# Kernel optimization log

Hardware: AMD Instinct MI355X
Metric: run time of the kernel (lower is better)

The kernel has to match this reference:

```python
import jax, jax.numpy as jnp
from jax import lax
import numpy as np

D_MODEL = 1024
BATCH = 4
SEQ = 8192
DEPTH = 2

HEAD_DIM = 64
H_GDN = (3 * D_MODEL) // (8 * HEAD_DIM)
H_MOBA = D_MODEL // (4 * HEAD_DIM)
H_MLSTM = D_MODEL // HEAD_DIM - H_GDN - H_MOBA
W_GDN = H_GDN * HEAD_DIM
W_MOBA = H_MOBA * HEAD_DIM
W_MLSTM = H_MLSTM * HEAD_DIM
MIX_WIDTH = W_GDN + W_MOBA + W_MLSTM
CONV_WIDTH = 4
GDN_CHUNK = 64
MLSTM_CHUNK = 64
MOBA_BLOCK = 256
MOBA_TOPK = 3
MOBA_Q_BLOCK = 128
D_FF = 2816
N_SUB = 3
ALPHA = (2 * DEPTH) ** 0.25
BETA_INIT = (8 * DEPTH) ** -0.25
ADA_INIT = 0.1
LN_EPS = 1e-5
NORM_EPS = 1e-6

IN_SIZES = [3 * W_GDN, H_GDN, H_GDN, W_GDN,
            3 * W_MOBA,
            2 * W_MLSTM, W_MLSTM, H_MLSTM, H_MLSTM, W_MLSTM]
IN_SPLITS = [int(s) for s in np.cumsum(IN_SIZES)[:-1]]
D_IN = int(sum(IN_SIZES))


def layer_norm(x, g, b):
    xf = x.astype(jnp.float32)
    mu = jnp.mean(xf, -1, keepdims=True)
    var = jnp.mean(jnp.square(xf - mu), -1, keepdims=True)
    return ((xf - mu) * lax.rsqrt(var + LN_EPS) * g + b).astype(x.dtype)


def modulate(x, shift, scale):
    return x * (1 + scale[:, None, :]) + shift[:, None, :]


def swiglu(h, w13, w2):
    a, b = jnp.split(h @ w13, 2, axis=-1)
    return (jax.nn.silu(a) * b) @ w2


def causal_conv_silu(x, w):
    y = lax.conv_general_dilated(x, w[:, None, :], window_strides=(1,), padding=[(CONV_WIDTH - 1, 0)],
                                 dimension_numbers=('NWC', 'WIO', 'NWC'), feature_group_count=x.shape[-1])
    return jax.nn.silu(y)


def split_heads(t):
    b_, t_, w = t.shape
    return t.reshape(b_, t_, w // HEAD_DIM, HEAD_DIM).transpose(0, 2, 1, 3)


def l2norm(x):
    return x * lax.rsqrt(jnp.sum(x * x, -1, keepdims=True) + NORM_EPS)


def to_chunks(a, size):
    b_, h_, t_ = a.shape[:3]
    return jnp.moveaxis(a.reshape(b_, h_, t_ // size, size, *a.shape[3:]), 2, 0)


def from_chunks(a):
    n, b_, h_, l, d = a.shape
    return jnp.moveaxis(a, 0, 2).reshape(b_, h_, n * l, d)


def gated_delta_rule(q, k, v, g, beta):
    b_, h_, t_, dk = q.shape
    dv = v.shape[-1]
    L = GDN_CHUNK
    q = to_chunks(q * dk ** -0.5, L); k = to_chunks(k, L); v = to_chunks(v, L)
    g = to_chunks(g, L); beta = to_chunks(beta, L)
    G = jnp.cumsum(g, axis=-1)
    incl = jnp.tril(jnp.ones((L, L), dtype=bool))
    strict = jnp.tril(jnp.ones((L, L), dtype=bool), -1)
    decay = jnp.exp(jnp.where(incl, G[..., :, None] - G[..., None, :], -jnp.inf))
    kb = k * beta[..., None]
    A = jnp.where(strict, jnp.einsum('nbhid,nbhjd->nbhij', kb, k) * decay, 0.0)
    M = A + jnp.eye(L, dtype=A.dtype)
    u = lax.linalg.triangular_solve(M, v * beta[..., None], left_side=True, lower=True, unit_diagonal=True)
    w = lax.linalg.triangular_solve(M, kb * jnp.exp(G)[..., None], left_side=True, lower=True, unit_diagonal=True)
    attn = jnp.einsum('nbhid,nbhjd->nbhij', q, k) * decay
    q_dec = q * jnp.exp(G)[..., None]
    k_dec = k * jnp.exp(G[..., -1:] - G)[..., None]
    g_last = jnp.exp(G[..., -1])

    def step(S, inp):
        q_i, w_i, u_i, k_i, a_i, gl_i = inp
        v_new = u_i - jnp.einsum('bhld,bhde->bhle', w_i, S)
        o = jnp.einsum('bhld,bhde->bhle', q_i, S) + jnp.einsum('bhls,bhse->bhle', a_i, v_new)
        S = S * gl_i[..., None, None] + jnp.einsum('bhld,bhle->bhde', k_i, v_new)
        return S, o

    S0 = jnp.zeros((b_, h_, dk, dv), q.dtype)
    _, o = lax.scan(step, S0, (q_dec, w, u, k_dec, attn, g_last))
    return from_chunks(o)


def moba_attention(q, k, v):
    b_, h_, t_, d = q.shape
    n_blk = -(-t_ // MOBA_BLOCK)
    top_k = min(MOBA_TOPK, n_blk)
    pad = n_blk * MOBA_BLOCK - t_
    kp = jnp.pad(k, ((0, 0), (0, 0), (0, pad), (0, 0)))
    vp = jnp.pad(v, ((0, 0), (0, 0), (0, pad), (0, 0)))
    k_blk = kp.reshape(b_, h_, n_blk, MOBA_BLOCK, d)
    v_blk = vp.reshape(b_, h_, n_blk, MOBA_BLOCK, d)
    k_mean = jnp.mean(k_blk, axis=3)
    scale = d ** -0.5
    bi = jnp.arange(b_)[:, None, None, None]
    hi = jnp.arange(h_)[None, :, None, None]
    blk_ids = jnp.arange(n_blk)
    n_sel = top_k * MOBA_BLOCK

    def one_block(qb):
        q0 = qb * MOBA_Q_BLOCK
        own = q0 // MOBA_BLOCK
        qc = lax.dynamic_slice_in_dim(q, q0, MOBA_Q_BLOCK, axis=2)
        gate = jnp.einsum('bhqd,bhnd->bhqn', qc, k_mean)
        gate = jnp.where(blk_ids < own, gate, -jnp.inf)
        _, sel = lax.top_k(gate, top_k)
        sel_ok = jnp.repeat(jnp.arange(top_k) < own, MOBA_BLOCK)
        k_sel = k_blk[bi, hi, sel].reshape(b_, h_, MOBA_Q_BLOCK, n_sel, d)
        v_sel = v_blk[bi, hi, sel].reshape(b_, h_, MOBA_Q_BLOCK, n_sel, d)
        s_sel = jnp.where(sel_ok, jnp.einsum('bhqd,bhqkd->bhqk', qc, k_sel) * scale, -jnp.inf)
        k_own = lax.dynamic_slice_in_dim(kp, own * MOBA_BLOCK, MOBA_BLOCK, axis=2)
        v_own = lax.dynamic_slice_in_dim(vp, own * MOBA_BLOCK, MOBA_BLOCK, axis=2)
        q_pos = q0 + jnp.arange(MOBA_Q_BLOCK)
        k_pos = own * MOBA_BLOCK + jnp.arange(MOBA_BLOCK)
        s_own = jnp.where(k_pos[None, :] <= q_pos[:, None],
                          jnp.einsum('bhqd,bhkd->bhqk', qc, k_own) * scale, -jnp.inf)
        p = jax.nn.softmax(jnp.concatenate([s_sel, s_own], -1).astype(jnp.float32), axis=-1).astype(q.dtype)
        return (jnp.einsum('bhqk,bhqkd->bhqd', p[..., :n_sel], v_sel)
                + jnp.einsum('bhqk,bhkd->bhqd', p[..., n_sel:], v_own))

    out = lax.map(one_block, jnp.arange(t_ // MOBA_Q_BLOCK))
    return from_chunks(out)


def mlstm_chunkwise(q, k, v, i_pre, logf):
    b_, h_, t_, d = q.shape
    L = MLSTM_CHUNK
    q = to_chunks(q, L); k = to_chunks(k * d ** -0.5, L); v = to_chunks(v, L)
    i_pre = to_chunks(i_pre, L); logf = to_chunks(logf, L)
    bcum = jnp.cumsum(logf, axis=-1)
    incl = jnp.tril(jnp.ones((L, L), dtype=bool))
    D = jnp.where(incl, bcum[..., :, None] - bcum[..., None, :] + i_pre[..., None, :], -jnp.inf)
    D_max = jnp.max(D, axis=-1)
    w_end = bcum[..., -1:] - bcum + i_pre
    qk = jnp.einsum('nbhtd,nbhsd->nbhts', q, k)

    def step(carry, inp):
        C, n, m = carry
        q_i, k_i, v_i, b_i, D_i, Dm_i, qk_i, we_i = inp
        inter = b_i + m[..., None]
        m_t = jnp.maximum(inter, Dm_i)
        a_inter = jnp.exp(inter - m_t)
        P = qk_i * jnp.exp(D_i - m_t[..., None])
        num = a_inter[..., None] * jnp.einsum('bhld,bhde->bhle', q_i, C) + jnp.einsum('bhls,bhse->bhle', P, v_i)
        den = a_inter * jnp.einsum('bhld,bhd->bhl', q_i, n) + jnp.sum(P, -1)
        h = num / jnp.maximum(jnp.abs(den), jnp.exp(-m_t))[..., None]
        inter_end = b_i[..., -1] + m
        m_new = jnp.maximum(inter_end, jnp.max(we_i, -1))
        s = jnp.exp(we_i - m_new[..., None])
        decay = jnp.exp(inter_end - m_new)
        C = decay[..., None, None] * C + jnp.einsum('bhl,bhld,bhle->bhde', s, k_i, v_i)
        n = decay[..., None] * n + jnp.einsum('bhl,bhld->bhd', s, k_i)
        return (C, n, m_new), h

    init = (jnp.zeros((b_, h_, d, d), q.dtype), jnp.zeros((b_, h_, d), q.dtype), jnp.zeros((b_, h_), q.dtype))
    _, h = lax.scan(step, init, (q, k, v, bcum, D, D_max, qk, w_end))
    return from_chunks(h)


def token_mixer(h, w_in, w_out, gdn_conv, gdn_a_log, gdn_dt_bias, gdn_norm,
                mlstm_conv, mlstm_i_bias, mlstm_f_bias, mlstm_norm):
    b_, t_, _ = h.shape
    dt = h.dtype
    f32 = jnp.float32
    qkv_a, a_a, b_a, z_a, qkv_b, qk_c, v_c, i_c, f_c, o_c = jnp.split(h @ w_in, IN_SPLITS, axis=-1)
    qa, ka, va = jnp.split(causal_conv_silu(qkv_a, gdn_conv), 3, axis=-1)
    qa = l2norm(split_heads(qa).astype(f32))
    ka = l2norm(split_heads(ka).astype(f32))
    va = split_heads(va).astype(f32)
    g = -jnp.exp(gdn_a_log.astype(f32)) * jax.nn.softplus((a_a + gdn_dt_bias).astype(f32))
    beta = jax.nn.sigmoid(b_a.astype(f32))
    oa = gated_delta_rule(qa, ka, va, g.transpose(0, 2, 1), beta.transpose(0, 2, 1)).transpose(0, 2, 1, 3)
    oa = oa * lax.rsqrt(jnp.mean(oa * oa, -1, keepdims=True) + NORM_EPS) * gdn_norm
    oa = (oa.reshape(b_, t_, W_GDN) * jax.nn.silu(z_a.astype(f32))).astype(dt)
    qb, kb, vb = jnp.split(qkv_b, 3, axis=-1)
    ob = moba_attention(split_heads(qb), split_heads(kb), split_heads(vb))
    ob = ob.transpose(0, 2, 1, 3).reshape(b_, t_, W_MOBA).astype(dt)
    qc, kc = jnp.split(causal_conv_silu(qk_c, mlstm_conv), 2, axis=-1)
    i_pre = (i_c + mlstm_i_bias).astype(f32).transpose(0, 2, 1)
    logf = jax.nn.log_sigmoid((f_c + mlstm_f_bias).astype(f32)).transpose(0, 2, 1)
    hc = mlstm_chunkwise(split_heads(qc).astype(f32), split_heads(kc).astype(f32),
                         split_heads(v_c).astype(f32), i_pre, logf).transpose(0, 2, 1, 3)
    hc = hc * jax.nn.sigmoid(o_c.astype(f32)).reshape(b_, t_, H_MLSTM, HEAD_DIM)
    mu = jnp.mean(hc, -1, keepdims=True)
    var = jnp.mean(jnp.square(hc - mu), -1, keepdims=True)
    hc = (hc - mu) * lax.rsqrt(var + NORM_EPS) * mlstm_norm.reshape(H_MLSTM, HEAD_DIM)
    hc = hc.reshape(b_, t_, W_MLSTM).astype(dt)
    return jnp.concatenate([oa, ob, hc], axis=-1) @ w_out


def setup_inputs(seed: int = 0) -> dict:
    key = jax.random.key(seed)
    ks = jax.random.split(key, 18)
    nrm = lambda k, shape, s: jax.random.normal(k, shape, jnp.float32) * s
    dt_init = jnp.exp(jax.random.uniform(ks[10], (DEPTH, H_GDN), jnp.float32,
                                         float(np.log(1e-3)), float(np.log(1e-1))))
    return {
        "x": nrm(ks[0], (BATCH, SEQ, D_MODEL), 1.0),
        "c": nrm(ks[1], (BATCH, D_MODEL), 1.0),
        "ada_w": nrm(ks[2], (DEPTH, D_MODEL, N_SUB * 3 * D_MODEL), ADA_INIT * D_MODEL ** -0.5),
        "ada_b": nrm(ks[3], (DEPTH, N_SUB * 3 * D_MODEL), 0.01),
        "ffn_w13": nrm(ks[4], (DEPTH, 2, D_MODEL, 2 * D_FF), D_MODEL ** -0.5),
# ... rest of the reference not shown
```

## Files before the change

### kernel.hip

```cpp
#include <hip/hip_runtime.h>
#include <hip/hip_cooperative_groups.h>
#include <cstdio>
namespace cg = cooperative_groups;

typedef unsigned short u16;
using bf16x8 = __attribute__((ext_vector_type(8))) short;
using f32x4  = __attribute__((ext_vector_type(4))) float;
using u32x4  = __attribute__((ext_vector_type(4))) unsigned;

#define NTOK 32768
#define SEQ 8192
#define DM 1024
#define DFF 2816
#define PROJ_LD 3200
#define NT 256
#define SMEM_BYTES 73728
#define ALPHA_F 1.4142135623730951f

#define MiB (1024ull*1024ull)
#define OFF_PROJ   (0ull)
#define OFF_GDNI   (200ull*MiB)
#define OFF_MLI    (320ull*MiB)
#define OFF_WT     (396ull*MiB)
#define OFF_VCT    (439ull*MiB)
// ... 349 lines not shown
#pragma unroll
          for (int j = 0; j < 4; ++j) {
            int row = brow + wr * 64 + m * 16 + fq * 4 + j;
            float a = acc[m][n][j], bv = acc[m][n + 2][j];
            hbuf[(size_t)row * DFF + hid] = f2bf(siluf(a) * bv);
          }
        }
    } else if (MODE == EPI_RES) {
#pragma unroll
      for (int n = 0; n < 4; ++n) {
        int col = bcol + wc * 64 + n * 16 + fr;
        float gate = ea.gs * (1.f + mod_get(p, ea.l, b, ea.sub * 3072 + 2048 + col));
#pragma unroll
        for (int m = 0; m < 4; ++m)
#pragma unroll
          for (int j = 0; j < 4; ++j) {
            int row = brow + wr * 64 + m * 16 + fq * 4 + j;
            size_t idx = (size_t)row * DM + col;
            p.out[idx] = ALPHA_F * ea.xres[idx] + gate * acc[m][n][j];
          }
      }
    } else {
      u16* proj = (u16*)(p.ws + OFF_PROJ);
      if (nt == 31) {
        float* gm = (float*)(p.ws + OFF_GM);
#pragma unroll
        for (int n = 0; n < 4; ++n) {
          int gc = wc * 64 + n * 16 + fr;
#pragma unroll
          for (int m = 0; m < 4; ++m)
#pragma unroll
            for (int j = 0; j < 4; ++j) { int row = brow + wr * 64 + m * 16 + fq * 4 + j; gm[(size_t)row * 128 + gc] = acc[m][n][j]; }
        }
      } else if (nt == 30) {
        float* gates = (float*)(p.ws + OFF_GATES);
#pragma unroll
        for (int n = 0; n < 4; ++n) {
          int gc = wc * 64 + n * 16 + fr;
          if (gc < 24) {
#pragma unroll
            for (int m = 0; m < 4; ++m)
#pragma unroll
              for (int j = 0; j < 4; ++j) { int row = brow + wr * 64 + m * 16 + fq * 4 + j; gates[(size_t)row * 24 + gc] = acc[m][n][j]; }
          }
        }
      } else if ((nt >= 15 && nt <= 17) || nt == 20 || nt == 21) {
        bool isc = nt < 18;
        u16* vt = (u16*)(p.ws + (isc ? OFF_VCT : OFF_VBT));
        int H = isc ? 6 : 4, cb = isc ? 1920 : 2560;
#pragma unroll
        for (int n = 0; n < 4; ++n) {
          int cc = bcol + wc * 64 + n * 16 + fr - cb; int head = cc >> 6, e = cc & 63;
#pragma unroll
          for (int m = 0; m < 4; ++m) {
            int tt = (brow - b * SEQ) + wr * 64 + m * 16 + fq * 4;
            u16 v0 = f2bf(acc[m][n][0]), v1 = f2bf(acc[m][n][1]), v2 = f2bf(acc[m][n][2]), v3 = f2bf(acc[m][n][3]);
            *(uint2*)(vt + ((size_t)(b * H + head) * 64 + e) * SEQ + tt) = make_uint2((unsigned)v0 | ((unsigned)v1 << 16), (unsigned)v2 | ((unsigned)v3 << 16));
          }
        }
      } else {
        int shift = nt < 15 ? 0 : (nt < 20 ? 384 : 640);
#pragma unroll
        for (int n = 0; n < 4; ++n) {
          int pc = bcol + wc * 64 + n * 16 + fr - shift;
#pragma unroll
          for (int m = 0; m < 4; ++m)
#pragma unroll
            for (int j = 0; j < 4; ++j) { int row = brow + wr * 64 + m * 16 + fq * 4 + j; proj[(size_t)row * PROJ_LD + pc] = f2bf(acc[m][n][j]); }
        }
      }
    }
  }
}

__device__ void mchain_item(const Params& p, int l, int bh, unsigned char* smem) {
  int b = bh / 6, h = bh % 6, tid = get_tid();
  float* bLs = (float*)smem; float* mws = bLs + 128;
  const float* gates = (const float*)(p.ws + OFF_GATES);
  __syncthreads();
  if (tid < 128) {
    float ib = p.mlstm_i_bias[l * 6 + h], fb = p.mlstm_f_bias[l * 6 + h];
    float bc = 0.f, mx = -INFINITY;
    size_t row = (size_t)b * SEQ + tid * 64;
    for (int s = 0; s < 64; ++s) {
      float ip = ld_agent(&gates[(row + s) * 24 + 12 + h]) + ib;
      float lf = logsigf(ld_agent(&gates[(row + s) * 24 + 18 + h]) + fb);
      bc += lf; mx = fmaxf(mx, ip - bc);
    }
    bLs[tid] = bc; mws[tid] = bc + mx;
  }
  __syncthreads();
  if (tid == 0) {
    float* mch = (float*)(p.ws + OFF_MCH) + bh * 129;
    float m = 0.f;
    for (int n = 0; n < 128; ++n) { mch[n] = m; m = fmaxf(bLs[n] + m, mws[n]); }
    mch[128] = m;
  }
}

__device__ void kmean_item(const Params& p, int item, unsigned char* smem) {
  int nb = item & 31, bh = item >> 5, b = bh >> 2, h = bh & 3, tid = get_tid();
  float* red = (float*)smem;
  const u16* proj = (const u16*)(p.ws + OFF_PROJ);
  int d = tid & 63, part = tid >> 6;
  float s = 0.f;
  for (int k = 0; k < 64; ++k) s += bf2f(proj[((size_t)b * SEQ + nb * 256 + part * 64 + k) * PROJ_LD + 1920 + h * 64 + d]);
  __syncthreads();
  red[tid] = s;
  __syncthreads();
  if (tid < 64) ((float*)(p.ws + OFF_KMEAN))[(size_t)item * 64 + tid] = (red[tid] + red[64 + tid] + red[128 + tid] + red[192 + tid]) * (1.f / 256.f);
}

__device__ __forceinline__ void conv_silu_tile(const u16* proj, int b, int t0, int pcol, const float* cw, int cwld, int ccol, float* dst, float post) {
  int tid = get_tid(), d = tid & 63, rg = tid >> 6;
  float w0 = cw[ccol + d], w1 = cw[cwld + ccol + d], w2 = cw[2 * cwld + ccol + d], w3 = cw[3 * cwld + ccol + d];
  int tl0 = t0 + rg * 16;
  const u16* base = proj + (size_t)b * SEQ * PROJ_LD + pcol + d;
  float xm3 = (tl0 - 3 >= 0) ? bf2f(base[(size_t)(tl0 - 3) * PROJ_LD]) : 0.f;
  float xm2 = (tl0 - 2 >= 0) ? bf2f(base[(size_t)(tl0 - 2) * PROJ_LD]) : 0.f;
  float xm1 = (tl0 - 1 >= 0) ? bf2f(base[(size_t)(tl0 - 1) * PROJ_LD]) : 0.f;
  float xr[16];
#pragma unroll
  for (int i = 0; i < 16; ++i) xr[i] = bf2f(base[(size_t)(tl0 + i) * PROJ_LD]);
#pragma unroll
  for (int i = 0; i < 16; ++i) {
    float x0 = xr[i];
    float y = w0 * xm3 + w1 * xm2 + w2 * xm1 + w3 * x0;
    dst[(rg * 16 + i) * 65 + d] = siluf(y) * post;
    xm3 = xm2; xm2 = xm1; xm1 = x0;
  }
}

__device__ void gdn_local_item(const Params& p, int l, int item, unsigned char* smem) {
  int n = item & 127, bh = item >> 7, b = bh / 6, h = bh % 6, tid = get_tid();
  float* qs = (float*)smem; float* ks = qs + 64 * 65; float* vs = ks + 64 * 65; float* As = vs + 64 * 65;
  float* Gs = As + 64 * 64; float* betas = Gs + 64; float* eGs = betas + 64;
  const u16* proj = (const u16*)(p.ws + OFF_PROJ);
  const float* gates = (const float*)(p.ws + OFF_GATES);
  u16* outb = (u16*)(p.ws + OFF_GDNI) + (size_t)item * GDNI_STRIDE;
  u16 *w_o = outb, *u_o = outb + 4096, *at_o = outb + 8192, *qd_o = outb + 12288, *kd_o = outb + 16384;
  int t0 = n * 64;
  __syncthreads();
  const float* cw = p.gdn_conv + (size_t)l * 4 * 1152;
  conv_silu_tile(proj, b, t0, h * 64, cw, 1152, h * 64, qs, 1.f);
  conv_silu_tile(proj, b, t0, 384 + h * 64, cw, 1152, 384 + h * 64, ks, 1.f);
  conv_silu_tile(proj, b, t0, 768 + h * 64, cw, 1152, 768 + h * 64, vs, 1.f);
  if (tid < 64) {
    size_t row = (size_t)b * SEQ + t0 + tid;
    float a = ld_agent(&gates[row * 24 + h]), br = ld_agent(&gates[row * 24 + 6 + h]);
    float g = -expf(p.gdn_a_log[l * 6 + h]) * softplusf(a + p.gdn_dt_bias[l * 6 + h]);
    float beta = 1.f / (1.f + expf(-br));
    float G = g;
#pragma unroll
    for (int o = 1; o < 64; o <<= 1) { float t = __shfl_up(G, o); if (tid >= o) G += t; }
    Gs[tid] = G; betas[tid] = beta; eGs[tid] = expf(G);
  }
  __syncthreads();
  {
    int row = tid >> 2, part = tid & 3;
    float sq = 0.f, sk = 0.f;
#pragma unroll
    for (int i = 0; i < 16; ++i) { float a = qs[row * 65 + part * 16 + i], c = ks[row * 65 + part * 16 + i]; sq += a * a; sk += c * c; }
    sq += __shfl_xor(sq, 1); sq += __shfl_xor(sq, 2); sk += __shfl_xor(sk, 1); sk += __shfl_xor(sk, 2);
    float rq = rsqrtf(sq + 1e-6f) * 0.125f, rk = rsqrtf(sk + 1e-6f);
#pragma unroll
    for (int i = 0; i < 16; ++i) { qs[row * 65 + part * 16 + i] *= rq; ks[row * 65 + part * 16 + i] *= rk; }
  }
  __syncthreads();
  {
    int ti = tid >> 4, tj = tid & 15;
    float kk[4][4], qk[4][4];
#pragma unroll
    for (int a = 0; a < 4; ++a)
#pragma unroll
      for (int c = 0; c < 4; ++c) { kk[a][c] = 0.f; qk[a][c] = 0.f; }
    if (tj <= ti) {
      for (int d = 0; d < 64; ++d) {
        float ki[4], qi[4], kj[4];
#pragma unroll
        for (int a = 0; a < 4; ++a) { ki[a] = ks[(ti * 4 + a) * 65 + d]; qi[a] = qs[(ti * 4 + a) * 65 + d]; kj[a] = ks[(tj * 4 + a) * 65 + d]; }
#pragma unroll
        for (int a = 0; a < 4; ++a)
#pragma unroll
          for (int c = 0; c < 4; ++c) { kk[a][c] += ki[a] * kj[c]; qk[a][c] += qi[a] * kj[c]; }
      }
    }
#pragma unroll
    for (int a = 0; a < 4; ++a) {
      int i = ti * 4 + a;
      u16 av[4];
#pragma unroll
      for (int c = 0; c < 4; ++c) {
        int j = tj * 4 + c;
        float dec = (j <= i) ? expf(Gs[i] - Gs[j]) : 0.f;
        As[i * 64 + j] = (j < i) ? betas[i] * kk[a][c] * dec : 0.f;
        av[c] = f2bf((j <= i) ? qk[a][c] * dec : 0.f);
      }
      *(uint2*)(at_o + i * 64 + tj * 4) = make_uint2((unsigned)av[0] | ((unsigned)av[1] << 16), (unsigned)av[2] | ((unsigned)av[3] << 16));
    }
  }
  __syncthreads();
  {
    int d = tid & 63, ig = tid >> 6;
    for (int ii = 0; ii < 16; ++ii) { int i = ig * 16 + ii; qd_o[i * 64 + d] = f2bf(qs[i * 65 + d] * eGs[i]); }
    int li = tid & 63;
    float kd = expf(Gs[63] - Gs[li]);
    for (int dd = 0; dd < 16; ++dd) { int dcol = ig * 16 + dd; kd_o[dcol * 64 + li] = f2bf(ks[li * 65 + dcol] * kd); }
    if (tid == 0) ((float*)(p.ws + OFF_GL))[item] = eGs[63];
  }
  __syncthreads();
  {
    int d = tid & 63, ig = tid >> 6;
    for (int ii = 0; ii < 16; ++ii) { int i = ig * 16 + ii; float bt = betas[i]; vs[i * 65 + d] *= bt; ks[i * 65 + d] *= bt * eGs[i]; }
  }
  __syncthreads();
  {
    int c = tid >> 1, half = tid & 1, cc = c & 63;
    float* buf = (c < 64) ? vs : ks;
    for (int i = 1; i < 64; ++i) {
      float s = 0.f;
      float s1 = 0.f; int j = half;
      for (; j + 2 < i; j += 4) { s += As[i * 64 + j] * buf[j * 65 + cc]; s1 += As[i * 64 + j + 2] * buf[(j + 2) * 65 + cc]; }
      for (; j < i; j += 2) s += As[i * 64 + j] * buf[j * 65 + cc];
      s += s1;
      s += __shfl_xor(s, 1);
      if (half == 0) buf[i * 65 + cc] -= s;
    }
  }
  __syncthreads();
  {
    int d = tid & 63, ig = tid >> 6;
    for (int ii = 0; ii < 16; ++ii) { int i = ig * 16 + ii; u_o[i * 64 + d] = f2bf(vs[i * 65 + d]); w_o[i * 64 + d] = f2bf(ks[i * 65 + d]); }
  }
}

__device__ void gdn_scan_item(const Params& p, int l, int bh, unsigned char* smem) {
  int b = bh / 6, h = bh % 6, tid = get_tid(), wid = tid >> 6, lane = tid & 63, fr = lane & 15, fq = lane >> 4;
  u16* Ws = (u16*)smem; u16* Us = Ws + 64 * 72; u16* ATs = Us + 64 * 72; u16* QDs = ATs + 64 * 72; u16* KDs = QDs + 64 * 72;
  u16* STs = KDs + 64 * 72; u16* VTs = STs + 64 * 72;
  u16* proj = (u16*)(p.ws + OFF_PROJ);
  const u16* gi = (const u16*)(p.ws + OFF_GDNI) + (size_t)bh * 128 * GDNI_STRIDE;
  const float* glast = (const float*)(p.ws + OFF_GL) + bh * 128;
  const float* gnorm = p.gdn_norm + l * 64;
  f32x4 st[4];
#pragma unroll
  for (int i = 0; i < 4; ++i) st[i] = (f32x4){0.f, 0.f, 0.f, 0.f};
  __syncthreads();
  for (int i = tid; i < 64 * 72; i += NT) STs[i] = 0;
  u32x4 pre[10], prb[10];
#pragma unroll
  for (int i = 0; i < 10; ++i) pre[i] = *(const u32x4*)(gi + (size_t)(i * 256 + tid) * 8);
#pragma unroll
  for (int i = 0; i < 10; ++i) { int q = i * 256 + tid; int mat = q >> 9, r = (q >> 3) & 63, c = q & 7; *(u32x4*)(Ws + mat * 64 * 72 + r * 72 + c * 8) = pre[i]; }
  __syncthreads();
  float gn[4];
#pragma unroll
  for (int nt = 0; nt < 4; ++nt) gn[nt] = gnorm[nt * 16 + fr];
  {
    const u16* g1 = gi + (size_t)GDNI_STRIDE;
#pragma unroll
    for (int i = 0; i < 10; ++i) pre[i] = *(const u32x4*)(g1 + (size_t)(i * 256 + tid) * 8);
  }
  auto step = [&](int n, u32x4 (&LD)[10], u32x4 (&WR)[10]) {
    if (n + 2 < 128) {
      const u16* g2 = gi + (size_t)(n + 2) * GDNI_STRIDE;
#pragma unroll
      for (int i = 0; i < 10; ++i) LD[i] = *(const u32x4*)(g2 + (size_t)(i * 256 + tid) * 8);
    }
    float gl = ld_agent(&glast[n]);
    float zr[4][4];
#pragma unroll
    for (int j = 0; j < 4; ++j) {
      size_t row = (size_t)b * SEQ + n * 64 + 16 * wid + fq * 4 + j;
#pragma unroll
      for (int nt = 0; nt < 4; ++nt) zr[j][nt] = bf2f(proj[row * PROJ_LD + 2176 + h * 64 + nt * 16 + fr]);
    }
    f32x4 c1[4];
#pragma unroll
    for (int i = 0; i < 4; ++i) c1[i] = (f32x4){0.f, 0.f, 0.f, 0.f};
#pragma unroll
    for (int ks = 0; ks < 2; ++ks) {
      bf16x8 a = ldfrag72(STs, 16 * wid + fr, ks, fq);
#pragma unroll
      for (int nt = 0; nt < 4; ++nt) c1[nt] = mfma16(a, ldfrag72(Ws, nt * 16 + fr, ks, fq), c1[nt]);
    }
#pragma unroll
    for (int nt = 0; nt < 4; ++nt) {
      int l_ = nt * 16 + fr;
      uint2 u4 = *(const uint2*)(Us + l_ * 72 + 16 * wid + fq * 4);
      u16 uu[4] = {(u16)(u4.x & 0xffffu), (u16)(u4.x >> 16), (u16)(u4.y & 0xffffu), (u16)(u4.y >> 16)};
#pragma unroll
      for (int j = 0; j < 4; ++j) { int e = 16 * wid + fq * 4 + j; VTs[e * 72 + l_] = f2bf(bf2f(uu[j]) - c1[nt][j]); }
    }
    __syncthreads();
    f32x4 o[4];
#pragma unroll
    for (int i = 0; i < 4; ++i) o[i] = (f32x4){0.f, 0.f, 0.f, 0.f};
#pragma unroll
    for (int ks = 0; ks < 2; ++ks) {
      bf16x8 a = ldfrag72(QDs, 16 * wid + fr, ks, fq);
#pragma unroll
      for (int nt = 0; nt < 4; ++nt) o[nt] = mfma16(a, ldfrag72(STs, nt * 16 + fr, ks, fq), o[nt]);
    }
#pragma unroll
    for (int ks = 0; ks < 2; ++ks) {
      bf16x8 a = ldfrag72(ATs, 16 * wid + fr, ks, fq);
#pragma unroll
      for (int nt = 0; nt < 4; ++nt) o[nt] = mfma16(a, ldfrag72(VTs, nt * 16 + fr, ks, fq), o[nt]);
    }
#pragma unroll
    for (int j = 0; j < 4; ++j) {
      float ss = o[0][j] * o[0][j] + o[1][j] * o[1][j] + o[2][j] * o[2][j] + o[3][j] * o[3][j];
      ss = red16_sum(ss);
      float rms = rsqrtf(ss * (1.f / 64.f) + 1e-6f);
      size_t row = (size_t)b * SEQ + n * 64 + 16 * wid + fq * 4 + j;
#pragma unroll
      for (int nt = 0; nt < 4; ++nt) {
        size_t idx = row * PROJ_LD + 2176 + h * 64 + nt * 16 + fr;
        float z = zr[j][nt];
        proj[idx] = f2bf(o[nt][j] * rms * gn[nt] * siluf(z));
      }
    }
#pragma unroll
    for (int nt = 0; nt < 4; ++nt) { st[nt][0] *= gl; st[nt][1] *= gl; st[nt][2] *= gl; st[nt][3] *= gl; }
#pragma unroll
    for (int ks = 0; ks < 2; ++ks) {
      bf16x8 a = ldfrag72(VTs, 16 * wid + fr, ks, fq);
#pragma unroll
      for (int nt = 0; nt < 4; ++nt) st[nt] = mfma16(a, ldfrag72(KDs, nt * 16 + fr, ks, fq), st[nt]);
    }
    __syncthreads();
#pragma unroll
    for (int nt = 0; nt < 4; ++nt)
#pragma unroll
      for (int j = 0; j < 4; ++j) STs[(16 * wid + fq * 4 + j) * 72 + nt * 16 + fr] = f2bf(st[nt][j]);
    if (n + 1 < 128) {
#pragma unroll
      for (int i = 0; i < 10; ++i) { int q = i * 256 + tid; int mat = q >> 9, r = (q >> 3) & 63, c = q & 7; *(u32x4*)(Ws + mat * 64 * 72 + r * 72 + c * 8) = WR[i]; }
    }
    __syncthreads();
  };
  for (int n = 0; n < 128; n += 2) { step(n, prb, pre); step(n + 1, pre, prb); }
}

__device__ void mlstm_local_item(const Params& p, int l, int item, unsigned char* smem) {
  int n = item & 127, bh = item >> 7, b = bh / 6, h = bh % 6, tid = get_tid();
  float* qs = (float*)smem; float* ks = qs + 64 * 65;
  float* bcs = ks + 64 * 65; float* ips = bcs + 64; float* mts = ips + 64; float* sws = mts + 64;
  const u16* proj = (const u16*)(p.ws + OFF_PROJ);
  const float* gates = (const float*)(p.ws + OFF_GATES);
  unsigned char* ob = p.ws + OFF_MLI + (size_t)item * MLI_STRIDE;
  u16 *qc_o = (u16*)ob, *P_o = qc_o + 4096, *sk_o = P_o + 4096;
  float* vec = (float*)(ob + 24576);
  const float* mch = (const float*)(p.ws + OFF_MCH) + bh * 129;
  int t0 = n * 64;
  __syncthreads();
  const float* cw = p.mlstm_conv + (size_t)l * 4 * 768;
  conv_silu_tile(proj, b, t0, 1152 + h * 64, cw, 768, h * 64, qs, 1.f);
  conv_silu_tile(proj, b, t0, 1536 + h * 64, cw, 768, 384 + h * 64, ks, 0.125f);
  if (tid < 64) {
    size_t row = (size_t)b * SEQ + t0 + tid;
    float ip = ld_agent(&gates[row * 24 + 12 + h]) + p.mlstm_i_bias[l * 6 + h];
    float lf = logsigf(ld_agent(&gates[row * 24 + 18 + h]) + p.mlstm_f_bias[l * 6 + h]);
    float bc = lf;
#pragma unroll
    for (int o = 1; o < 64; o <<= 1) { float t = __shfl_up(bc, o); if (tid >= o) bc += t; }
    float pm = ip - bc;
#pragma unroll
    for (int o = 1; o < 64; o <<= 1) { float t = __shfl_up(pm, o); if (tid >= o) pm = fmaxf(pm, t); }
    float m_in = ld_agent(&mch[n]), m_new = ld_agent(&mch[n + 1]);
    float inter = bc + m_in;
    float mt = fmaxf(inter, bc + pm);
    float bL = __shfl(bc, 63);
    float wend = bL - bc + ip;
    bcs[tid] = bc; ips[tid] = ip; mts[tid] = mt; sws[tid] = expf(wend - m_new);
    vec[tid] = expf(inter - mt);
    vec[64 + tid] = expf(-mt);
    if (tid == 0) vec[256] = expf(bL + m_in - m_new);
  }
  __syncthreads();
  {
    int ti = tid >> 4, tj = tid & 15;
    float qk[4][4];
#pragma unroll
    for (int a = 0; a < 4; ++a)
#pragma unroll
      for (int c = 0; c < 4; ++c) qk[a][c] = 0.f;
    if (tj <= ti) {
      for (int d = 0; d < 64; ++d) {
        float qi[4], kj[4];
#pragma unroll
        for (int a = 0; a < 4; ++a) { qi[a] = qs[(ti * 4 + a) * 65 + d]; kj[a] = ks[(tj * 4 + a) * 65 + d]; }
#pragma unroll
        for (int a = 0; a < 4; ++a)
#pragma unroll
          for (int c = 0; c < 4; ++c) qk[a][c] += qi[a] * kj[c];
      }
    }
#pragma unroll
    for (int a = 0; a < 4; ++a) {
      int i = ti * 4 + a;
      u16 pv[4]; float rs = 0.f;
#pragma unroll
      for (int c = 0; c < 4; ++c) {
        int j = tj * 4 + c;
        float pe = (j <= i) ? qk[a][c] * expf(bcs[i] - bcs[j] + ips[j] - mts[i]) : 0.f;
        rs += pe; pv[c] = f2bf(pe);
      }
      *(uint2*)(P_o + i * 64 + tj * 4) = make_uint2((unsigned)pv[0] | ((unsigned)pv[1] << 16), (unsigned)pv[2] | ((unsigned)pv[3] << 16));
      rs = red16_sum(rs);
      if (tj == 0) vec[128 + i] = rs;
    }
  }
  {
    int d = tid & 63, ig = tid >> 6;
    for (int ii = 0; ii < 16; ++ii) { int i = ig * 16 + ii; qc_o[i * 64 + d] = f2bf(qs[i * 65 + d]); }
    int li = tid & 63;
    float sw = sws[li];
    for (int dd = 0; dd < 16; ++dd) { int dcol = ig * 16 + dd; sk_o[dcol * 64 + li] = f2bf(sw * ks[li * 65 + dcol]); }
    if (tid < 64) {
      float s = 0.f;
      for (int i = 0; i < 64; ++i) s += sws[i] * ks[i * 65 + tid];
      vec[192 + tid] = s;
    }
  }
}

__device__ void mlstm_scan_item(const Params& p, int l, int bh, unsigned char* smem) {
  int b = bh / 6, h = bh % 6, tid = get_tid(), wid = tid >> 6, lane = tid & 63, fr = lane & 15, fq = lane >> 4;
  u16* QCs = (u16*)smem; u16* Ps = QCs + 64 * 72; u16* SKs = Ps + 64 * 72; u16* VTs = SKs + 64 * 72; u16* CTs = VTs + 64 * 72;
  float* nvec = (float*)(CTs + 64 * 72); float* qn = nvec + 64; float* vecs = qn + 64;
  u16* proj = (u16*)(p.ws + OFF_PROJ);
  const unsigned char* mi = p.ws + OFF_MLI + (size_t)bh * 128 * MLI_STRIDE;
  const u16* vct = (const u16*)(p.ws + OFF_VCT) + (size_t)bh * 64 * SEQ;
  const float* mnorm = p.mlstm_norm + l * 384 + h * 64;
  f32x4 ct[4];
#pragma unroll
  for (int i = 0; i < 4; ++i) ct[i] = (f32x4){0.f, 0.f, 0.f, 0.f};
  __syncthreads();
  for (int i = tid; i < 64 * 72; i += NT) CTs[i] = 0;
  if (tid < 64) nvec[tid] = 0.f;
  u32x4 pre[8], prb[8]; f32x4 prev = (f32x4){0.f, 0.f, 0.f, 0.f}, prvb = (f32x4){0.f, 0.f, 0.f, 0.f};
  {
    const u16* g2 = (const u16*)mi;
#pragma unroll
    for (int i = 0; i < 6; ++i) pre[i] = *(const u32x4*)(g2 + (size_t)(i * 256 + tid) * 8);
#pragma unroll
    for (int i = 0; i < 2; ++i) { int q = i * 256 + tid; int r = q >> 3, c = q & 7; pre[6 + i] = *(const u32x4*)(vct + (size_t)r * SEQ + c * 8); }
    if (tid < 80) prev = *(const f32x4*)(mi + 24576 + tid * 16);
#pragma unroll
    for (int i = 0; i < 6; ++i) { int q = i * 256 + tid; int mat = q >> 9, r = (q >> 3) & 63, c = q & 7; *(u32x4*)(QCs + mat * 64 * 72 + r * 72 + c * 8) = pre[i]; }
#pragma unroll
    for (int i = 0; i < 2; ++i) { int q = i * 256 + tid; int r = q >> 3, c = q & 7; *(u32x4*)(VTs + r * 72 + c * 8) = pre[6 + i]; }
    if (tid < 80) *(f32x4*)(vecs + tid * 4) = prev;
  }
  __syncthreads();
  float mn[4];
#pragma unroll
  for (int nt = 0; nt < 4; ++nt) mn[nt] = mnorm[nt * 16 + fr];
  {
    const unsigned char* m1 = mi + (size_t)MLI_STRIDE;
    const u16* g1 = (const u16*)m1;
#pragma unroll
    for (int i = 0; i < 6; ++i) pre[i] = *(const u32x4*)(g1 + (size_t)(i * 256 + tid) * 8);
#pragma unroll
    for (int i = 0; i < 2; ++i) { int q = i * 256 + tid; int r = q >> 3, c = q & 7; pre[6 + i] = *(const u32x4*)(vct + (size_t)r * SEQ + 64 + c * 8); }
    if (tid < 80) prev = *(const f32x4*)(m1 + 24576 + tid * 16);
  }
  auto step = [&](int n, u32x4 (&LD)[8], f32x4& LDV, u32x4 (&WR)[8], f32x4& WRV) {
    if (n + 2 < 128) {
      const unsigned char* m2 = mi + (size_t)(n + 2) * MLI_STRIDE;
      const u16* g2 = (const u16*)m2;
#pragma unroll
      for (int i = 0; i < 6; ++i) LD[i] = *(const u32x4*)(g2 + (size_t)(i * 256 + tid) * 8);
#pragma unroll
      for (int i = 0; i < 2; ++i) { int q = i * 256 + tid; int r = q >> 3, c = q & 7; LD[6 + i] = *(const u32x4*)(vct + (size_t)r * SEQ + (n + 2) * 64 + c * 8); }
      if (tid < 80) LDV = *(const f32x4*)(m2 + 24576 + tid * 16);
    }
    float orw[4][4];
#pragma unroll
    for (int j = 0; j < 4; ++j) {
      size_t row = (size_t)b * SEQ + n * 64 + 16 * wid + fq * 4 + j;
#pragma unroll
      for (int nt = 0; nt < 4; ++nt) orw[j][nt] = bf2f(proj[row * PROJ_LD + 2816 + h * 64 + nt * 16 + fr]);
    }
    {
      int l_ = tid >> 2, part = tid & 3;
      float s = 0.f;
#pragma unroll
      for (int i = 0; i < 16; ++i) s += bf2f(QCs[l_ * 72 + part * 16 + i]) * nvec[part * 16 + i];
      s += __shfl_xor(s, 1); s += __shfl_xor(s, 2);
      if (part == 0) qn[l_] = s;
    }
    __syncthreads();
    float decay = vecs[256];
    f32x4 a1[4], a2[4];
#pragma unroll
    for (int i = 0; i < 4; ++i) { a1[i] = (f32x4){0.f, 0.f, 0.f, 0.f}; a2[i] = (f32x4){0.f, 0.f, 0.f, 0.f}; }
#pragma unroll
    for (int ks = 0; ks < 2; ++ks) {
      bf16x8 a = ldfrag72(QCs, 16 * wid + fr, ks, fq);
#pragma unroll
      for (int nt = 0; nt < 4; ++nt) a1[nt] = mfma16(a, ldfrag72(CTs, nt * 16 + fr, ks, fq), a1[nt]);
    }
#pragma unroll
    for (int ks = 0; ks < 2; ++ks) {
      bf16x8 a = ldfrag72(Ps, 16 * wid + fr, ks, fq);
#pragma unroll
      for (int nt = 0; nt < 4; ++nt) a2[nt] = mfma16(a, ldfrag72(VTs, nt * 16 + fr, ks, fq), a2[nt]);
    }
#pragma unroll
    for (int j = 0; j < 4; ++j) {
      int l_ = 16 * wid + fq * 4 + j;
      float ai = vecs[l_], en = vecs[64 + l_], rs = vecs[128 + l_];
      float den = ai * qn[l_] + rs;
      float dn = fmaxf(fabsf(den), en);
      float inv = 1.f / dn;
      size_t row = (size_t)b * SEQ + n * 64 + l_;
      float hv[4]; float s = 0.f;
#pragma unroll
      for (int nt = 0; nt < 4; ++nt) {
        size_t idx = row * PROJ_LD + 2816 + h * 64 + nt * 16 + fr;
        float og = sigmf(orw[j][nt]);
        hv[nt] = (ai * a1[nt][j] + a2[nt][j]) * inv * og;
        s += hv[nt];
      }
      s = red16_sum(s);
      float mu = s * (1.f / 64.f);
      float q = 0.f;
#pragma unroll
      for (int nt = 0; nt < 4; ++nt) { float d = hv[nt] - mu; q += d * d; }
      q = red16_sum(q);
      float rstd = rsqrtf(q * (1.f / 64.f) + 1e-6f);
#pragma unroll
      for (int nt = 0; nt < 4; ++nt) {
        size_t idx = row * PROJ_LD + 2816 + h * 64 + nt * 16 + fr;
        proj[idx] = f2bf((hv[nt] - mu) * rstd * mn[nt]);
      }
    }
#pragma unroll
    for (int nt = 0; nt < 4; ++nt) { ct[nt][0] *= decay; ct[nt][1] *= decay; ct[nt][2] *= decay; ct[nt][3] *= decay; }
#pragma unroll
    for (int ks = 0; ks < 2; ++ks) {
      bf16x8 a = ldfrag72(VTs, 16 * wid + fr, ks, fq);
#pragma unroll
      for (int nt = 0; nt < 4; ++nt) ct[nt] = mfma16(a, ldfrag72(SKs, nt * 16 + fr, ks, fq), ct[nt]);
    }
    float nnew = 0.f;
    if (tid < 64) nnew = decay * nvec[tid] + vecs[192 + tid];
    __syncthreads();
#pragma unroll
    for (int nt = 0; nt < 4; ++nt)
#pragma unroll
      for (int j = 0; j < 4; ++j) CTs[(16 * wid + fq * 4 + j) * 72 + nt * 16 + fr] = f2bf(ct[nt][j]);
    if (tid < 64) nvec[tid] = nnew;
    if (n + 1 < 128) {
#pragma unroll
      for (int i = 0; i < 6; ++i) { int q = i * 256 + tid; int mat = q >> 9, r = (q >> 3) & 63, c = q & 7; *(u32x4*)(QCs + mat * 64 * 72 + r * 72 + c * 8) = WR[i]; }
#pragma unroll
      for (int i = 0; i < 2; ++i) { int q = i * 256 + tid; int r = q >> 3, c = q & 7; *(u32x4*)(VTs + r * 72 + c * 8) = WR[6 + i]; }
      if (tid < 80) *(f32x4*)(vecs + tid * 4) = WRV;
    }
    __syncthreads();
  };
  for (int n = 0; n < 128; n += 2) { step(n, prb, prvb, pre, prev); step(n + 1, pre, prev, prb, prvb); }
}

__device__ __forceinline__ bool moba_next(int& blk, int& kt, int own, int nown, unsigned um) {
  ++kt;
  for (;;) {
    if (blk > own) return false;
    bool isown = (blk == own);
    bool sel = isown || ((um >> blk) & 1u);
    int ntile = isown ? nown : 4;
    if (sel && kt < ntile) return true;
    ++blk; kt = 0;
  }
}
__device__ void moba_item(const Params& p, int idx, unsigned char* smem) {
  int qt = 127 - (idx >> 4), bh = idx & 15, b = bh >> 2, h = bh & 3;
  int tid = get_tid(), wid = tid >> 6, lane = tid & 63, fr = lane & 15, fq = lane >> 4;
  int t0 = qt * 64, own = t0 >> 8;
  u16* KV = (u16*)smem;
  u16* Qs = KV + 4 * 64 * 72; u16* Ps = Qs + 64 * 72;
  float* km = (float*)(Ps + 64 * 72);
  float* gate = km + 32 * 64;
  unsigned* selm = (unsigned*)(gate + 64 * 33);
  unsigned* uni = selm + 64;
  u16* proj = (u16*)(p.ws + OFF_PROJ);
  const u16* vbt = (const u16*)(p.ws + OFF_VBT) + (size_t)bh * 64 * SEQ;
  const u16* kbase = proj + (size_t)b * SEQ * PROJ_LD + 1920 + h * 64;
  const float* kmean = (const float*)(p.ws + OFF_KMEAN) + (size_t)bh * 32 * 64;
  __syncthreads();
#pragma unroll
  for (int i = 0; i < 2; ++i) { int q = i * 256 + tid; int r = q >> 3, c = q & 7; *(u32x4*)(Qs + r * 72 + c * 8) = *(const u32x4*)(proj + ((size_t)b * SEQ + t0 + r) * PROJ_LD + 2560 + h * 64 + c * 8); }
  if (tid == 0) *uni = 0u;
  {
    const float* gm = (const float*)(p.ws + OFF_GM) + ((size_t)b * SEQ + t0) * 128 + h * 32;
    for (int i = tid; i < 64 * 32; i += NT) { int q = i >> 5, nb = i & 31; if (nb < own) gate[q * 33 + nb] = gm[(size_t)q * 128 + nb]; }
  }
  __syncthreads();
  if (tid < 64) {
    unsigned m = 0u;
    for (int r = 0; r < 3; ++r) {
      float best = -INFINITY; int bi = -1;
      for (int nb = 0; nb < own; ++nb) { float gv = gate[tid * 33 + nb]; if (!((m >> nb) & 1u) && gv > best) { best = gv; bi = nb; } }
      if (bi >= 0) m |= (1u << bi);
    }
    selm[tid] = m;
    if (m) atomicOr(uni, m);
  }
  __syncthreads();
  unsigned um = *uni;
  bf16x8 qf[2];
  qf[0] = ldfrag72(Qs, 16 * wid + fr, 0, fq); qf[1] = ldfrag72(Qs, 16 * wid + fr, 1, fq);
  unsigned mysel[4]; float mrun[4], lrun[4];
#pragma unroll
  for (int j = 0; j < 4; ++j) { mysel[j] = selm[16 * wid + fq * 4 + j]; mrun[j] = -INFINITY; lrun[j] = 0.f; }
  f32x4 o[4];
#pragma unroll
  for (int i = 0; i < 4; ++i) o[i] = (f32x4){0.f, 0.f, 0.f, 0.f};
  int nown = ((t0 - own * 256) >> 6) + 1;
  int blk = 0, kt = -1;
  bool have = moba_next(blk, kt, own, nown, um);
  u32x4 pk[2], pv[2];
  {
    int key0 = blk * 256 + kt * 64;
#pragma unroll
    for (int i = 0; i < 2; ++i) {
      int q = i * 256 + tid; int r = q >> 3, c = q & 7;
      pk[i] = *(const u32x4*)(kbase + (size_t)(key0 + r) * PROJ_LD + c * 8);
      pv[i] = *(const u32x4*)(vbt + (size_t)r * SEQ + key0 + c * 8);
    }
#pragma unroll
    for (int i = 0; i < 2; ++i) {
      int q = i * 256 + tid; int r = q >> 3, c = q & 7;
      *(u32x4*)(KV + r * 72 + c * 8) = pk[i];
      *(u32x4*)(KV + 64 * 72 + r * 72 + c * 8) = pv[i];
    }
  }
  __syncthreads();
  int it = 0;
  while (have) {
    int cblk = blk, ckt = kt;
    bool hn = moba_next(blk, kt, own, nown, um);
    if (hn) {
      int key0n = blk * 256 + kt * 64;
#pragma unroll
// ... 55 lines not shown
        int q = i * 256 + tid; int r = q >> 3, c = q & 7;
        *(u32x4*)(Kn + r * 72 + c * 8) = pk[i];
        *(u32x4*)(Kn + 64 * 72 + r * 72 + c * 8) = pv[i];
      }
    }
    __syncthreads();
    have = hn; ++it;
  }
#pragma unroll
  for (int j = 0; j < 4; ++j) {
    float inv = 1.f / lrun[j];
    size_t row = (size_t)b * SEQ + t0 + 16 * wid + fq * 4 + j;
#pragma unroll
    for (int nt = 0; nt < 4; ++nt) proj[row * PROJ_LD + 2560 + h * 64 + nt * 16 + fr] = f2bf(o[nt][j] * inv);
  }
}

__device__ __forceinline__ void grid_barrier(unsigned* bar, unsigned target) {
  asm volatile("s_waitcnt vmcnt(0) lgkmcnt(0)" ::: "memory");
  __syncthreads();
  if (threadIdx.x == 0) {
    __builtin_amdgcn_fence(__ATOMIC_RELEASE, "agent");
    asm volatile("s_waitcnt vmcnt(0)" ::: "memory");
    __hip_atomic_fetch_add(bar, 1u, __ATOMIC_RELAXED, __HIP_MEMORY_SCOPE_AGENT);
    while (__hip_atomic_load(bar, __ATOMIC_RELAXED, __HIP_MEMORY_SCOPE_AGENT) < target) __builtin_amdgcn_s_sleep(2);
    __builtin_amdgcn_fence(__ATOMIC_ACQUIRE, "agent");
    asm volatile("s_waitcnt vmcnt(0)" ::: "memory");
  }
  __syncthreads();
  asm volatile("buffer_inv sc1\n\ts_waitcnt vmcnt(0)" ::: "memory");
}

__global__ void __launch_bounds__(NT, 2) fwd_megakernel(Params p) {
  __shared__ __attribute__((aligned(16))) unsigned char smem[SMEM_BYTES];
  cg::grid_group grid = cg::this_grid();
  int* ctr = (int*)(p.ws + OFF_CTR);
  u16* wt = (u16*)(p.ws + OFF_WT);
  u16* Abuf = (u16*)(p.ws + OFF_GDNI);
  u16* hbuf = (u16*)(p.ws + OFF_PROJ);
  int ph = 0;
#define PH_BEGIN if (ph >= p.ph_lo && ph < p.ph_hi) {
#define PH_END } ++ph; if (p.coop && ph > p.ph_lo && ph < p.ph_hi) { grid_barrier(gbar, (unsigned)(ph - p.ph_lo) * gridDim.x); }
  unsigned* gbar = (unsigned*)(p.ws + OFF_CTR) + 1024;
  if (p.coop) grid.sync();
  PH_BEGIN
    for (int it = blockIdx.x; it < 576 + NCONV_ITEMS; it += gridDim.x) {
      if (it < 576) modp_item(p, it, smem); else convert_item(p, 0, it - 576, smem);
    }
  PH_END
  PH_BEGIN
    mod_finalize(p);
  PH_END
  PH_BEGIN
    ln_phase(p, false, 0, 0, true, 0, 0);
  PH_END
  for (int l0 = 0; l0 < 2; ++l0) {
    int l = l0; asm volatile("" : "+s"(l));
    EpiArgs ea;
    PH_BEGIN
      ea.xres = nullptr; ea.l = l; ea.sub = 0; ea.gs = 0.f;
      gemm_phase<EPI_SWIGLU>(p, Abuf, DM, wt + WT13_OFF(0), 1024, 44, ea, smem, -1, true);
    PH_END
    PH_BEGIN
      ea.xres = (l == 0) ? p.x : p.out; ea.l = l; ea.sub = 0; ea.gs = 0.5f;
      gemm_phase<EPI_RES>(p, hbuf, DFF, wt + WT2_OFF(0), 2816, 8, ea, smem);
    PH_END
    PH_BEGIN
      ln_phase(p, true, l, 0, true, l, 1);
    PH_END
    PH_BEGIN
      for (int it = blockIdx.x; it < 512; it += gridDim.x) u_item(p, l, it, smem);
    PH_END
    PH_BEGIN
      ea.xres = nullptr; ea.l = l; ea.sub = 1; ea.gs = 0.f;
      gemm_phase<EPI_PROJ>(p, Abuf, DM, wt + WTIN_OFF, 1024, 31, ea, smem, -1, true);
      gemm_phase<EPI_PROJ>(p, Abuf, DM, wt + WTIN_OFF, 1024, 31, ea, smem, 31);
      { float* xbz = (float*)(p.ws + OFF_XBAR);
        for (int i = blockIdx.x * NT + get_tid(); i < 128 * 1024; i += gridDim.x * NT) xbz[i] = 0.f; }
    PH_END
    PH_BEGIN
      int* c = ctr + (l * 3 + 0) * 16;
      for (;;) {
        int it = next_item(c);
        if (it >= 24 + 3072) break;
        if (it < 24) mchain_item(p, l, it, smem);
        else gdn_local_item(p, l, it - 24, smem);
      }
    PH_END
    PH_BEGIN
      int* c = ctr + (l * 3 + 1) * 16;
      if (blockIdx.x < 24) { __builtin_amdgcn_s_setprio(3); gdn_scan_item(p, l, blockIdx.x, smem); __builtin_amdgcn_s_setprio(0); }
      if (!(gridDim.x == 512 && blockIdx.x >= 256 && blockIdx.x < 280))
      for (;;) {
        int it = next_item(c) + 24;
        if (it >= 24 + 3072 + 1024) break;
        if (it < 3096) mlstm_local_item(p, l, it - 24, smem);
        else moba_item(p, it - 3096, smem);
      }
    PH_END
    PH_BEGIN
      int* c = ctr + (l * 3 + 2) * 16;
      if (blockIdx.x < 24) { __builtin_amdgcn_s_setprio(3); mlstm_scan_item(p, l, blockIdx.x, smem); __builtin_amdgcn_s_setprio(0); }
      if (!(gridDim.x == 512 && blockIdx.x >= 256 && blockIdx.x < 280))
      for (;;) {
        int it = next_item(c) + 24;
        if (it >= 24 + 1024) break;
        moba_item(p, 1024 + it - 24, smem);
      }
    PH_END
    PH_BEGIN
      ea.xres = p.out; ea.l = l; ea.sub = 1; ea.gs = 1.0f;
      gemm_phase<EPI_RES>(p, hbuf + 2176, PROJ_LD, wt + WTOUT_OFF, 1024, 8, ea, smem);
    PH_END
    PH_BEGIN
      ln_phase(p, true, l, 1, true, l, 2);
    PH_END
    PH_BEGIN
      ea.xres = nullptr; ea.l = l; ea.sub = 2; ea.gs = 0.f;
      gemm_phase<EPI_SWIGLU>(p, Abuf, DM, wt + WT13_OFF(1), 1024, 44, ea, smem, -1, true);
    PH_END
    PH_BEGIN
      ea.xres = p.out; ea.l = l; ea.sub = 2; ea.gs = 0.5f;
      gemm_phase<EPI_RES>(p, hbuf, DFF, wt + WT2_OFF(1), 2816, 8, ea, smem);
    PH_END
    PH_BEGIN
      ln_phase(p, true, l, 2, l == 0, 1, 0);
      if (l == 0) for (int it = blockIdx.x; it < NCONV_ITEMS; it += gridDim.x) convert_item(p, 1, it, smem);
    PH_END
  }
}

#define N_PHASES 29

extern "C" void kernel_launch(void* const* d_in, const int* in_sizes, int n_in, void* d_out, int out_size,
                              void* d_ws, size_t ws_size, hipStream_t stream) {
  static int grid_blocks = 0;
  if (!grid_blocks) {
    int dev = 0, cus = 0, per_cu = 0;
    hipGetDevice(&dev);
    hipDeviceGetAttribute(&cus, hipDeviceAttributeMultiprocessorCount, dev);
    hipOccupancyMaxActiveBlocksPerMultiprocessor(&per_cu, fwd_megakernel, NT, 0);
    if (per_cu > 2) per_cu = 2;
    if (per_cu < 1) per_cu = 1;
    grid_blocks = cus * per_cu;
  }
  if (ws_size < WS_NEEDED) { fprintf(stderr, "workspace too small: %zu\n", ws_size); return; }
  Params p{};
  const float** f = (const float**)d_in;
  p.x = f[0]; p.c = f[1]; p.ada_w = f[2]; p.ada_b = f[3]; p.w13 = f[4]; p.w2 = f[5]; p.w_in = f[6]; p.w_out = f[7];
  p.gdn_conv = f[8]; p.gdn_a_log = f[9]; p.gdn_dt_bias = f[10]; p.gdn_norm = f[11]; p.mlstm_conv = f[12];
  p.mlstm_i_bias = f[13]; p.mlstm_f_bias = f[14]; p.mlstm_norm = f[15]; p.ln_g = f[16]; p.ln_b = f[17];
  p.out = (float*)d_out; p.ws = (unsigned char*)d_ws;
  p.ph_lo = 0; p.ph_hi = N_PHASES; p.coop = 1; p.pad = 0;
  hipMemsetAsync((unsigned char*)d_ws + OFF_CTR, 0, 128 * 1024 + 512 * 1024, stream);
  void* args[] = {&p};
  hipError_t e = hipLaunchCooperativeKernel((void*)fwd_megakernel, dim3(grid_blocks), dim3(NT), args, 0, stream);
  if (e != hipSuccess) fprintf(stderr, "cooperative launch failed: %s (grid %d)\n", hipGetErrorString(e), grid_blocks);
}
```

Measured before the change: 10.50 ms.

## Merge mLSTM local work into the GDN phase and run both scans concurrently

The mLSTM local items move into the same work-stealing phase as the GDN local items. The GDN and mLSTM scans now run at the same time on separate blocks, alongside all MoBA items, which removes one grid-wide barrier phase per layer. A per-head flag, written by the mchain item with a release fence, lets the mLSTM local items spin-wait on the m-chain instead of relying on a phase barrier. The scan loops also drop register double-buffering and keep z and o-gate values packed to lower register pressure. The risks are spinning items stalling the work queue and less latency hiding in the scans.

Result: faster. 9.571 ms (-8.8%).

```diff
diff --git a/kernel.hip b/kernel.hip
--- a/kernel.hip
+++ b/kernel.hip
@@ -455,9 +455,10 @@
     float ib = p.mlstm_i_bias[l * 6 + h], fb = p.mlstm_f_bias[l * 6 + h];
     float bc = 0.f, mx = -INFINITY;
     size_t row = (size_t)b * SEQ + tid * 64;
+#pragma unroll 8
     for (int s = 0; s < 64; ++s) {
-      float ip = ld_agent(&gates[(row + s) * 24 + 12 + h]) + ib;
-      float lf = logsigf(ld_agent(&gates[(row + s) * 24 + 18 + h]) + fb);
+      float ip = gates[(row + s) * 24 + 12 + h] + ib;
+      float lf = logsigf(gates[(row + s) * 24 + 18 + h] + fb);
       bc += lf; mx = fmaxf(mx, ip - bc);
     }
     bLs[tid] = bc; mws[tid] = bc + mx;
@@ -466,8 +467,11 @@
   if (tid == 0) {
     float* mch = (float*)(p.ws + OFF_MCH) + bh * 129;
     float m = 0.f;
-    for (int n = 0; n < 128; ++n) { mch[n] = m; m = fmaxf(bLs[n] + m, mws[n]); }
-    mch[128] = m;
+    for (int n = 0; n < 128; ++n) { __hip_atomic_store(&mch[n], m, __ATOMIC_RELAXED, __HIP_MEMORY_SCOPE_AGENT); m = fmaxf(bLs[n] + m, mws[n]); }
+    __hip_atomic_store(&mch[128], m, __ATOMIC_RELAXED, __HIP_MEMORY_SCOPE_AGENT);
+    __builtin_amdgcn_fence(__ATOMIC_RELEASE, "agent");
+    asm volatile("s_waitcnt vmcnt(0)" ::: "memory");
+    __hip_atomic_store((int*)(p.ws + OFF_CTR) + 512 + l * 32 + bh, 1, __ATOMIC_RELAXED, __HIP_MEMORY_SCOPE_AGENT);
   }
 }
 
@@ -626,9 +630,6 @@
 #pragma unroll
   for (int i = 0; i < 10; ++i) { int q = i * 256 + tid; int mat = q >> 9, r = (q >> 3) & 63, c = q & 7; *(u32x4*)(Ws + mat * 64 * 72 + r * 72 + c * 8) = pre[i]; }
   __syncthreads();
-  float gn[4];
-#pragma unroll
-  for (int nt = 0; nt < 4; ++nt) gn[nt] = gnorm[nt * 16 + fr];
   {
     const u16* g1 = gi + (size_t)GDNI_STRIDE;
 #pragma unroll
@@ -641,12 +642,13 @@
       for (int i = 0; i < 10; ++i) LD[i] = *(const u32x4*)(g2 + (size_t)(i * 256 + tid) * 8);
     }
     float gl = ld_agent(&glast[n]);
-    float zr[4][4];
+    unsigned zr[4][2];
 #pragma unroll
     for (int j = 0; j < 4; ++j) {
       size_t row = (size_t)b * SEQ + n * 64 + 16 * wid + fq * 4 + j;
 #pragma unroll
-      for (int nt = 0; nt < 4; ++nt) zr[j][nt] = bf2f(proj[row * PROJ_LD + 2176 + h * 64 + nt * 16 + fr]);
+      for (int k = 0; k < 2; ++k)
+        zr[j][k] = (unsigned)proj[row * PROJ_LD + 2176 + h * 64 + (2 * k) * 16 + fr] | ((unsigned)proj[row * PROJ_LD + 2176 + h * 64 + (2 * k + 1) * 16 + fr] << 16);
     }
     f32x4 c1[4];
 #pragma unroll
@@ -690,8 +692,8 @@
 #pragma unroll
       for (int nt = 0; nt < 4; ++nt) {
         size_t idx = row * PROJ_LD + 2176 + h * 64 + nt * 16 + fr;
-        float z = zr[j][nt];
-        proj[idx] = f2bf(o[nt][j] * rms * gn[nt] * siluf(z));
+        float z = bf2f((u16)(zr[j][nt >> 1] >> ((nt & 1) * 16)));
+        proj[idx] = f2bf(o[nt][j] * rms * gnorm[nt * 16 + fr] * siluf(z));
       }
     }
 #pragma unroll
@@ -741,6 +743,12 @@
     float pm = ip - bc;
 #pragma unroll
     for (int o = 1; o < 64; o <<= 1) { float t = __shfl_up(pm, o); if (tid >= o) pm = fmaxf(pm, t); }
+    {
+      const int* mflag = (const int*)(p.ws + OFF_CTR) + 512 + l * 32 + bh;
+      while (__hip_atomic_load(mflag, __ATOMIC_RELAXED, __HIP_MEMORY_SCOPE_AGENT) == 0) __builtin_amdgcn_s_sleep(8);
+      __builtin_amdgcn_fence(__ATOMIC_ACQUIRE, "agent");
+      asm volatile("s_waitcnt vmcnt(0)" ::: "memory");
+    }
     float m_in = ld_agent(&mch[n]), m_new = ld_agent(&mch[n + 1]);
     float inter = bc + m_in;
     float mt = fmaxf(inter, bc + pm);
@@ -813,7 +821,7 @@
   __syncthreads();
   for (int i = tid; i < 64 * 72; i += NT) CTs[i] = 0;
   if (tid < 64) nvec[tid] = 0.f;
-  u32x4 pre[8], prb[8]; f32x4 prev = (f32x4){0.f, 0.f, 0.f, 0.f}, prvb = (f32x4){0.f, 0.f, 0.f, 0.f};
+  u32x4 pre[8]; f32x4 prev = (f32x4){0.f, 0.f, 0.f, 0.f};
   {
     const u16* g2 = (const u16*)mi;
 #pragma unroll
@@ -828,34 +836,23 @@
     if (tid < 80) *(f32x4*)(vecs + tid * 4) = prev;
   }
   __syncthreads();
-  float mn[4];
-#pragma unroll
-  for (int nt = 0; nt < 4; ++nt) mn[nt] = mnorm[nt * 16 + fr];
-  {
-    const unsigned char* m1 = mi + (size_t)MLI_STRIDE;
-    const u16* g1 = (const u16*)m1;
-#pragma unroll
-    for (int i = 0; i < 6; ++i) pre[i] = *(const u32x4*)(g1 + (size_t)(i * 256 + tid) * 8);
-#pragma unroll
-    for (int i = 0; i < 2; ++i) { int q = i * 256 + tid; int r = q >> 3, c = q & 7; pre[6 + i] = *(const u32x4*)(vct + (size_t)r * SEQ + 64 + c * 8); }
-    if (tid < 80) prev = *(const f32x4*)(m1 + 24576 + tid * 16);
-  }
   auto step = [&](int n, u32x4 (&LD)[8], f32x4& LDV, u32x4 (&WR)[8], f32x4& WRV) {
-    if (n + 2 < 128) {
-      const unsigned char* m2 = mi + (size_t)(n + 2) * MLI_STRIDE;
+    if (n + 1 < 128) {
+      const unsigned char* m2 = mi + (size_t)(n + 1) * MLI_STRIDE;
       const u16* g2 = (const u16*)m2;
 #pragma unroll
       for (int i = 0; i < 6; ++i) LD[i] = *(const u32x4*)(g2 + (size_t)(i * 256 + tid) * 8);
 #pragma unroll
-      for (int i = 0; i < 2; ++i) { int q = i * 256 + tid; int r = q >> 3, c = q & 7; LD[6 + i] = *(const u32x4*)(vct + (size_t)r * SEQ + (n + 2) * 64 + c * 8); }
+      for (int i = 0; i < 2; ++i) { int q = i * 256 + tid; int r = q >> 3, c = q & 7; LD[6 + i] = *(const u32x4*)(vct + (size_t)r * SEQ + (n + 1) * 64 + c * 8); }
       if (tid < 80) LDV = *(const f32x4*)(m2 + 24576 + tid * 16);
     }
-    float orw[4][4];
+    unsigned orw[4][2];
 #pragma unroll
     for (int j = 0; j < 4; ++j) {
       size_t row = (size_t)b * SEQ + n * 64 + 16 * wid + fq * 4 + j;
 #pragma unroll
-      for (int nt = 0; nt < 4; ++nt) orw[j][nt] = bf2f(proj[row * PROJ_LD + 2816 + h * 64 + nt * 16 + fr]);
+      for (int k = 0; k < 2; ++k)
+        orw[j][k] = (unsigned)proj[row * PROJ_LD + 2816 + h * 64 + (2 * k) * 16 + fr] | ((unsigned)proj[row * PROJ_LD + 2816 + h * 64 + (2 * k + 1) * 16 + fr] << 16);
     }
     {
       int l_ = tid >> 2, part = tid & 3;
@@ -894,7 +891,7 @@
 #pragma unroll
       for (int nt = 0; nt < 4; ++nt) {
         size_t idx = row * PROJ_LD + 2816 + h * 64 + nt * 16 + fr;
-        float og = sigmf(orw[j][nt]);
+        float og = sigmf(bf2f((u16)(orw[j][nt >> 1] >> ((nt & 1) * 16))));
         hv[nt] = (ai * a1[nt][j] + a2[nt][j]) * inv * og;
         s += hv[nt];
       }
@@ -908,7 +905,7 @@
 #pragma unroll
       for (int nt = 0; nt < 4; ++nt) {
         size_t idx = row * PROJ_LD + 2816 + h * 64 + nt * 16 + fr;
-        proj[idx] = f2bf((hv[nt] - mu) * rstd * mn[nt]);
+        proj[idx] = f2bf((hv[nt] - mu) * rstd * mnorm[nt * 16 + fr]);
       }
     }
 #pragma unroll
@@ -936,7 +933,7 @@
     }
     __syncthreads();
   };
-  for (int n = 0; n < 128; n += 2) { step(n, prb, prvb, pre, prev); step(n + 1, pre, prev, prb, prvb); }
+  for (int n = 0; n < 128; ++n) step(n, pre, prev, pre, prev);
 }
 
 __device__ __forceinline__ bool moba_next(int& blk, int& kt, int own, int nown, unsigned um) {
@@ -1158,30 +1155,21 @@
       int* c = ctr + (l * 3 + 0) * 16;
       for (;;) {
         int it = next_item(c);
-        if (it >= 24 + 3072) break;
+        if (it >= 24 + 3072 + 3072) break;
         if (it < 24) mchain_item(p, l, it, smem);
-        else gdn_local_item(p, l, it - 24, smem);
+        else if (it < 3096) gdn_local_item(p, l, it - 24, smem);
+        else mlstm_local_item(p, l, it - 3096, smem);
       }
     PH_END
     PH_BEGIN
       int* c = ctr + (l * 3 + 1) * 16;
       if (blockIdx.x < 24) { __builtin_amdgcn_s_setprio(3); gdn_scan_item(p, l, blockIdx.x, smem); __builtin_amdgcn_s_setprio(0); }
-      if (!(gridDim.x == 512 && blockIdx.x >= 256 && blockIdx.x < 280))
+      else if (blockIdx.x < 48) { __builtin_amdgcn_s_setprio(3); mlstm_scan_item(p, l, blockIdx.x - 24, smem); __builtin_amdgcn_s_setprio(0); }
+      if (!(gridDim.x == 512 && blockIdx.x >= 256 && blockIdx.x < 304))
       for (;;) {
-        int it = next_item(c) + 24;
-        if (it >= 24 + 3072 + 1024) break;
-        if (it < 3096) mlstm_local_item(p, l, it - 24, smem);
-        else moba_item(p, it - 3096, smem);
-      }
-    PH_END
-    PH_BEGIN
-      int* c = ctr + (l * 3 + 2) * 16;
-      if (blockIdx.x < 24) { __builtin_amdgcn_s_setprio(3); mlstm_scan_item(p, l, blockIdx.x, smem); __builtin_amdgcn_s_setprio(0); }
-      if (!(gridDim.x == 512 && blockIdx.x >= 256 && blockIdx.x < 280))
-      for (;;) {
-        int it = next_item(c) + 24;
-        if (it >= 24 + 1024) break;
-        moba_item(p, 1024 + it - 24, smem);
+        int it = next_item(c);
+        if (it >= 2048) break;
+        moba_item(p, it, smem);
       }
     PH_END
     PH_BEGIN
@@ -1206,7 +1194,7 @@
   }
 }
 
-#define N_PHASES 29
+#define N_PHASES 27
 
 extern "C" void kernel_launch(void* const* d_in, const int* in_sizes, int n_in, void* d_out, int out_size,
                               void* d_ws, size_t ws_size, hipStream_t stream) {
```
